# Kernel tuning notes

Measured on AMD Instinct MI355X. Metric: run time of the kernel, lower is better.

The kernel has to match this reference:

```python
import jax, jax.numpy as jnp
from jax import lax

D_MODEL = 1024
BATCH = 2
SEQ = 8192
DEPTH = 2
DEC_BATCH = 128
DEC_SEQ = 8
PAST_LEN = 2048
PAGE_SIZE = 128

N_A = DEPTH // 2
N_B = DEPTH - N_A
D_CONV = D_MODEL
CONV_W = 3
N_HEADS = 16
HEAD_DIM = D_MODEL // N_HEADS
N_KV_HEADS = 4
GROUP = N_HEADS // N_KV_HEADS
CMP_BLK = 32
CMP_STRIDE = 16
CMP_RATIO = CMP_BLK // CMP_STRIDE
CMP_HID = HEAD_DIM
SEL_BLK = 64
TOP_N = 16
WINDOW = 512
Q_BLK = 64
D_FF = ((8 * D_MODEL // 3 + 255) // 256) * 256
RMS_EPS = 1e-6
BIG = 1e9
NEG = -1e30


def rmsnorm(x, w):
    xf = x.astype(jnp.float32)
    y = xf * lax.rsqrt(jnp.mean(xf * xf, axis=-1, keepdims=True) + RMS_EPS)
    return (y * w.astype(jnp.float32)).astype(x.dtype)


def swiglu(x, w_in, w_out):
    g, u = jnp.split(x @ w_in, 2, axis=-1)
    return (jax.nn.silu(g) * u) @ w_out


def short_conv_mixer(xn, w_in, conv_w, w_out, prefix):
    b, c, u = jnp.split(xn @ w_in, 3, axis=-1)
    v = c * u
    vp = jnp.concatenate([prefix.astype(v.dtype), v], axis=1)
    T = v.shape[1]
    conv = conv_w[0] * vp[:, 0:T]
    for j in range(1, CONV_W):
        conv = conv + conv_w[j] * vp[:, j:j + T]
    return (b * conv) @ w_out, vp[:, -(CONV_W - 1):]


def masked_softmax(s, mask):
    s = jnp.where(mask, s, NEG)
    m = jnp.max(s, axis=-1, keepdims=True)
    e = jnp.where(mask, jnp.exp(s - m), 0.0)
    return e / jnp.maximum(jnp.sum(e, axis=-1, keepdims=True), 1e-30)


def shared_kv(h, kv_norm_w, kv_w):
    N, T, _ = h.shape
    return (rmsnorm(h, kv_norm_w) @ kv_w).reshape(N, T, 3, 2, N_KV_HEADS, HEAD_DIM)


def compress(kv, cmp_pe, cmp_w1, cmp_w2):
    N, L = kv.shape[:2]
    kv = jnp.pad(kv, ((0, 0), (0, (-L) % CMP_STRIDE), (0, 0), (0, 0), (0, 0)))
    C = kv.shape[1] // CMP_STRIDE
    NC = C - CMP_RATIO + 1
    chunks = kv.reshape(N, C, CMP_STRIDE, 2, N_KV_HEADS, HEAD_DIM)
    w1 = cmp_w1.reshape(2, CMP_RATIO, CMP_STRIDE, HEAD_DIM, CMP_HID)
    part = jnp.einsum('ncjkgd,krjdh->rnckgh', chunks, w1)
    pre = part[0, :, 0:NC]
    for r in range(1, CMP_RATIO):
        pre = pre + part[r, :, r:r + NC]
    pe_bias = jnp.einsum('kjd,kjdh->kh', cmp_pe, cmp_w1)
    hid = jax.nn.silu(pre + pe_bias[:, None, :])
    out = jnp.einsum('nckgh,khe->nckge', hid, cmp_w2)
    ends = jnp.arange(NC) * CMP_STRIDE + CMP_BLK - 1
    return out, ends


def sel_blocks(kv):
    N, L = kv.shape[:2]
    kv = jnp.pad(kv, ((0, 0), (0, (-L) % SEL_BLK), (0, 0), (0, 0), (0, 0)))
    kv = kv.reshape(N, -1, SEL_BLK, 2, N_KV_HEADS, HEAD_DIM)
    return jnp.moveaxis(kv, 4, 1)


def query_side(xn, w_in):
    N, T, _ = xn.shape
    proj = xn @ w_in
    q = proj[..., :N_HEADS * HEAD_DIM].reshape(N, T, N_KV_HEADS, GROUP, HEAD_DIM) * (HEAD_DIM ** -0.5)
    g = jax.nn.sigmoid(proj[..., N_HEADS * HEAD_DIM:].astype(jnp.float32)).astype(xn.dtype)
    return q, g.reshape(N, T, N_KV_HEADS, GROUP, 3)


def nsa_block(q, g, q_pos, kvc, cmp_end, kvs, kvw, kw_pos):
    N, T = q.shape[:2]
    s_c = jnp.einsum('ntgrd,ncgd->ntgrc', q, kvc[:, :, 0]).astype(jnp.float32)
    mask_c = (cmp_end[None, :] <= q_pos[:, None])[None, :, None, None, :]
    p_c = masked_softmax(s_c, mask_c)
    o_c = jnp.einsum('ntgrc,ncgd->ntgrd', p_c.astype(kvc.dtype), kvc[:, :, 1])
    NC = kvc.shape[1]
    NSEL = kvs.shape[2]
    c_start = jnp.arange(NC) * CMP_STRIDE
    s_start = jnp.arange(NSEL) * SEL_BLK
    overlap = jnp.clip(jnp.minimum(c_start[:, None] + CMP_BLK, s_start[None, :] + SEL_BLK)
                       - jnp.maximum(c_start[:, None], s_start[None, :]), 0, None)
    agg = overlap.astype(jnp.float32) / CMP_STRIDE
    imp = jnp.einsum('ntgrc,cj->ntgj', p_c, agg)
    valid = s_start[None, :] <= q_pos[:, None]
    cur = (q_pos // SEL_BLK)[:, None]
    j = jnp.arange(NSEL)[None, :]
    forced = (j == 0) | (j == cur) | (j == cur - 1)
    score = jnp.where((valid & forced)[None, :, None, :], BIG,
                      jnp.where(valid[None, :, None, :], imp, -BIG))
    _, idx = lax.top_k(score, min(TOP_N, NSEL))
    K = idx.shape[-1]
    n_ix = jnp.arange(N)[:, None, None, None]
    g_ix = jnp.arange(N_KV_HEADS)[None, None, :, None]
    sel = kvs[n_ix, g_ix, idx]
    sel = sel.reshape(N, T, N_KV_HEADS, K * SEL_BLK, 2, HEAD_DIM)
    tok = (idx[..., None] * SEL_BLK + jnp.arange(SEL_BLK)).reshape(N, T, N_KV_HEADS, K * SEL_BLK)
    mask_s = (tok <= q_pos[None, :, None, None])[:, :, :, None, :]
    s_s = jnp.einsum('ntgrd,ntgkd->ntgrk', q, sel[..., 0, :]).astype(jnp.float32)
    p_s = masked_softmax(s_s, mask_s)
    o_s = jnp.einsum('ntgrk,ntgkd->ntgrd', p_s.astype(sel.dtype), sel[..., 1, :])
    s_w = jnp.einsum('ntgrd,nkgd->ntgrk', q, kvw[:, :, 0]).astype(jnp.float32)
    mask_w = ((kw_pos[None, :] <= q_pos[:, None]) & (kw_pos[None, :] >= q_pos[:, None] - WINDOW)
              & (kw_pos[None, :] >= 0))[None, :, None, None, :]
    p_w = masked_softmax(s_w, mask_w)
    o_w = jnp.einsum('ntgrk,nkgd->ntgrd', p_w.astype(kvw.dtype), kvw[:, :, 1])
    return g[..., 0:1] * o_c + g[..., 1:2] * o_s + g[..., 2:3] * o_w


def nsa_prompt(xn, w_in, w_out, ctx):
    kvc, cmp_end, kvs, kvw = ctx
    N, T, _ = xn.shape
    q, g = query_side(xn, w_in)
    nb = T // Q_BLK
    kvw_pad = jnp.pad(kvw, ((0, 0), (WINDOW, 0), (0, 0), (0, 0), (0, 0)))

    def block(args):
        qb, gb, start = args
        q_pos = start + jnp.arange(Q_BLK)
        kw = lax.dynamic_slice_in_dim(kvw_pad, start, WINDOW + Q_BLK, axis=1)
        kw_pos = start - WINDOW + jnp.arange(WINDOW + Q_BLK)
        return nsa_block(qb, gb, q_pos, kvc, cmp_end, kvs, kw, kw_pos)

    def to_blocks(a):
        return a.reshape(N, nb, Q_BLK, *a.shape[2:]).swapaxes(0, 1)

    o = lax.map(block, (to_blocks(q), to_blocks(g), jnp.arange(nb) * Q_BLK))
    o = o.swapaxes(0, 1).reshape(N, T, N_HEADS * HEAD_DIM)
    return o @ w_out


def nsa_sample(xn, w_in, w_out, ctx):
    kvc, cmp_end, kvs, kvw, kw_pos = ctx
    N, T, _ = xn.shape
    q, g = query_side(xn, w_in)

    def step(args):
        qt, gt, pos = args
        return nsa_block(qt[:, None], gt[:, None], pos[None], kvc, cmp_end, kvs, kvw, kw_pos)[:, 0]

    o = lax.map(step, (q.swapaxes(0, 1), g.swapaxes(0, 1), PAST_LEN + jnp.arange(T)))
    o = o.swapaxes(0, 1).reshape(N, T, N_HEADS * HEAD_DIM)
    return o @ w_out


def prompt_kv_side(h, kv_norm_w, kv_w, cmp_pe, cmp_w1, cmp_w2):
    kv = shared_kv(h, kv_norm_w, kv_w)
    kvc, ends = compress(kv[:, :, 0], cmp_pe, cmp_w1, cmp_w2)
    kvs = sel_blocks(kv[:, :, 1])
    kvw = kv[:, :, 2]
    keep = min(WINDOW, h.shape[1])
    return (kvc, ends, kvs, kvw), (kv[:, :, 0], kv[:, :, 1], kvw[:, -keep:])


def sample_kv_side(h, cache_cmp_kv, cache_slc_kv, state_win_kv, page_table, kv_norm_w, kv_w, cmp_pe, cmp_w1, cmp_w2):
    N, T, _ = h.shape
    kv = shared_kv(h, kv_norm_w, kv_w)

    def past(pool):
        return pool[page_table].reshape(N, -1, 2, N_KV_HEADS, HEAD_DIM)

    full_cmp = jnp.concatenate([past(cache_cmp_kv), kv[:, :, 0]], axis=1)
    full_slc = jnp.concatenate([past(cache_slc_kv), kv[:, :, 1]], axis=1)
    kvc, ends = compress(full_cmp, cmp_pe, cmp_w1, cmp_w2)
    kvs = sel_blocks(full_slc)
    win = jnp.concatenate([state_win_kv, kv[:, :, 2]], axis=1)
    w_len = state_win_kv.shape[1]
    kw_pos = PAST_LEN - w_len + jnp.arange(w_len + T)
    keep = min(WINDOW, PAST_LEN + T)
    return (kvc, ends, kvs, win, kw_pos), (kv[:, :, 0], kv[:, :, 1], win[:, -keep:])


def trunk(x, conv_prefix, kv_side, nsa_mixer, norm_w, final_norm_w, a_in_w, a_conv_w, a_out_w,
          b_in_w, b_out_w, ffn_in_w, ffn_out_w):
    h = x
    conv_states = []
    ctx, kv_rows = None, None
    for l in range(DEPTH):
        xn = rmsnorm(h, norm_w[l, 0])
        if l < N_A:
            y, st = short_conv_mixer(xn, a_in_w[l], a_conv_w[l], a_out_w[l], conv_prefix[l])
            conv_states.append(st)
        else:
            if l == N_A:
                ctx, kv_rows = kv_side(h)
            y = nsa_mixer(xn, b_in_w[l - N_A], b_out_w[l - N_A], ctx)
        h = h + y
        h = h + swiglu(rmsnorm(h, norm_w[l, 1]), ffn_in_w[l], ffn_out_w[l])
    return rmsnorm(h, final_norm_w), jnp.stack(conv_states), kv_rows


def setup_inputs(seed: int = 0) -> dict:
    key = jax.random.key(seed)
    ks = jax.random.split(key, 24)
    f32 = jnp.float32

    def nrm(k, shape, scale):
        return jax.random.normal(k, shape, f32) * scale

    n_pages = PAST_LEN // PAGE_SIZE
    n_used = DEC_BATCH * n_pages
    n_pool = n_used + max(1, n_used // 4)
    page_table = jax.random.permutation(ks[0], n_pool)[:n_used].reshape(DEC_BATCH, n_pages).astype(jnp.int32)
    kv_row = (2, N_KV_HEADS, HEAD_DIM)
    qg = N_HEADS * HEAD_DIM + 3 * N_HEADS
    return {
        'x_prompt': nrm(ks[1], (BATCH, SEQ, D_MODEL), 1.0),
        'x_sample': nrm(ks[2], (DEC_BATCH, DEC_SEQ, D_MODEL), 1.0),
        'cache_cmp_kv': nrm(ks[3], (n_pool, PAGE_SIZE) + kv_row, 1.0),
        'cache_slc_kv': nrm(ks[4], (n_pool, PAGE_SIZE) + kv_row, 1.0),
        'state_win_kv': nrm(ks[5], (DEC_BATCH, min(WINDOW, PAST_LEN)) + kv_row, 1.0),
        'state_conv': nrm(ks[6], (N_A, DEC_BATCH, CONV_W - 1, D_CONV), 1.0),
        'page_table': page_table,
        'norm_w': 1.0 + nrm(ks[7], (DEPTH, 2, D_MODEL), 0.02),
        'final_norm_w': 1.0 + nrm(ks[8], (D_MODEL,), 0.02),
        'a_in_w': nrm(ks[9], (N_A, D_MODEL, 3 * D_CONV), D_MODEL ** -0.5),
        'a_conv_w': nrm(ks[10], (N_A, CONV_W, D_CONV), CONV_W ** -0.5),
        'a_out_w': nrm(ks[11], (N_A, D_CONV, D_MODEL), D_CONV ** -0.5),
        'b_in_w': nrm(ks[12], (N_B, D_MODEL, qg), D_MODEL ** -0.5),
        'b_out_w': nrm(ks[13], (N_B, N_HEADS * HEAD_DIM, D_MODEL), (N_HEADS * HEAD_DIM) ** -0.5),
        'kv_norm_w': 1.0 + nrm(ks[14], (D_MODEL,), 0.02),
        'kv_w': nrm(ks[15], (D_MODEL, 3 * 2 * N_KV_HEADS * HEAD_DIM), D_MODEL ** -0.5),
        'cmp_pe': nrm(ks[16], (2, CMP_BLK, HEAD_DIM), 0.1),
        'cmp_w1': nrm(ks[17], (2, CMP_BLK, HEAD_DIM, CMP_HID), (CMP_BLK * HEAD_DIM) ** -0.5),
        'cmp_w2': nrm(ks[18], (2, CMP_HID, HEAD_DIM), CMP_HID ** -0.5),
# ... rest of the reference not shown
```

## Files before the change

### kernel.hip

```cpp
#include <hip/hip_runtime.h>
#include <cstdio>
#include <cstdint>
namespace pg8 {
#define PG8_LAS __attribute__((address_space(3)))
typedef unsigned short bf16_t;
typedef short bf16x8 __attribute__((ext_vector_type(8)));
typedef float f32x4 __attribute__((ext_vector_type(4)));
typedef unsigned u32x4 __attribute__((ext_vector_type(4)));
constexpr int BM = 256, BK = 64, HALF = 128, HTB = HALF * BK * 2  , STAGE_BYTES = 8 * HTB, NXCD = 8, WGM = 8;

__host__ __device__ __forceinline__ int lds_byte(int r, int c) { const int st = (r >> 4) * 2 + (c >> 5), rr = r & 15, cc = c & 31, ob = rr * 64 + cc * 2; return st * 1024 + (ob ^ (((ob >> 9) & 1) << 5)); }
__host__ __device__ __forceinline__ void stage_rc(int b, int& R, int& C) { const int st = b / 1024, sb = b % 1024, swz = sb ^ (((sb >> 9) & 1) << 5); R = (st >> 1) * 16 + swz / 64; C = (st & 1) * 32 + (swz % 64) / 2; }
__host__ __device__ __forceinline__ int perm32(int rho) { const int n = rho >> 4, i = rho & 15; return 8 * (i >> 2) + 4 * n + (i & 3); }

struct Unit { int pm, pn; };
struct Gemm { const bf16_t* A; const bf16_t* Bt; int M, N, K; };

struct StaticOrder {
    int nM, nN, nwg, G, c;
    __host__ __device__ void init(int M, int N, int G_, int c_) { nM = M / BM; nN = N / BM; nwg = nM * nN; G = G_; c = c_; }
    __host__ __device__ bool next(int i, Unit& u) const {
        const long L = (long)i * G + c; if (L >= nwg) return false;
        int wgid = (int)L; { const int q = nwg / NXCD, r = nwg % NXCD, xcd = wgid % NXCD, off = wgid / NXCD; wgid = (xcd < r ? xcd * (q + 1) : r * (q + 1) + (xcd - r) * q) + off; }
        const int nig = WGM * nN, gid = wgid / nig, fm = gid * WGM, gsz = (nM - fm) < WGM ? (nM - fm) : WGM;
// ... 296 lines not shown
__device__ __forceinline__ unsigned xb_xcc_id() { return (unsigned)__builtin_amdgcn_s_getreg((3 << 11) | 20) & 0xFu; }
#define XB_SPIN(cond, bar) do { unsigned _sp = 0; while (cond) { __builtin_amdgcn_s_sleep(1); \
    if ((++_sp & 255u) == 0u) { if (xb_ld(&(bar)[XB_TMO])) break; if (_sp > XB_SPIN_CAP) { atomicAdd(&(bar)[XB_TMO], 1u); break; } } } } while (0)

struct XcdBarrier {
    unsigned* bar; unsigned x;
    volatile LAS unsigned* st;
};

__device__ __forceinline__ XcdBarrier xcd_barrier_post(unsigned* bar, volatile LAS unsigned* st) {
    XcdBarrier b; b.bar = bar; b.x = xb_xcc_id(); b.st = st;
    if (threadIdx.x == 0) (void)xb_add(&bar[XB_XCNT(b.x)], 1u);
    return b;
}
__device__ __forceinline__ void xcd_barrier_complete(unsigned* bar, unsigned x, unsigned& nloc, unsigned& nx) {
    const unsigned G = gridDim.x * gridDim.y * gridDim.z;
    unsigned sum, cnt, mine, sp = 0u;
    for (;;) {
        sum = 0u; cnt = 0u; mine = 0u;
#pragma unroll
        for (unsigned j = 0; j < 16; ++j) { const unsigned c = xb_ld(&bar[XB_XCNT(j)]); sum += c; cnt += (c > 0u) ? 1u : 0u; mine = (j == x) ? c : mine; }
        if (sum == G) break;
        __builtin_amdgcn_s_sleep(1);
        if ((++sp & 255u) == 0u) { if (xb_ld(&bar[XB_TMO])) break; if (sp > XB_SPIN_CAP) { atomicAdd(&bar[XB_TMO], 1u); break; } }
    }
    nloc = mine > 0u ? mine : 1u; nx = cnt > 0u ? cnt : 1u;
}

__device__ __forceinline__ void xcd_barrier(const XcdBarrier& b) {
    asm volatile("s_waitcnt vmcnt(0)" ::: "memory");
    __syncthreads();
    if (threadIdx.x == 0) {
        unsigned* bar = b.bar;
        __builtin_amdgcn_s_waitcnt(0);
        unsigned nloc = b.st[0], nx = b.st[1];
        if (nloc == 0u) { xcd_barrier_complete(bar, b.x, nloc, nx); b.st[0] = nloc; b.st[1] = nx; }
        const unsigned old = xb_add(&bar[XB_XSUB(b.x)], 1u);
        const unsigned gen = old / nloc;
        if (old + 1u == (gen + 1u) * nloc) {
            __builtin_amdgcn_fence(__ATOMIC_RELEASE, "agent");
            asm volatile("s_waitcnt vmcnt(0)" ::: "memory");
            const unsigned og = xb_add(&bar[XB_TOP], 1u);
            const unsigned tg = og / nx;
            if (og + 1u == (tg + 1u) * nx) xb_add(&bar[XB_TOPGEN], 1u);
            else XB_SPIN(xb_ld(&bar[XB_TOPGEN]) == tg, bar);
            __builtin_amdgcn_fence(__ATOMIC_ACQUIRE, "agent");
            xb_add(&bar[XB_XGEN(b.x)], 1u);
            asm volatile("s_waitcnt vmcnt(0)" ::: "memory");
        } else {
            XB_SPIN(xb_ld(&bar[XB_XGEN(b.x)]) == gen, bar);
            __builtin_amdgcn_fence(__ATOMIC_ACQUIRE, "agent");
            asm volatile("s_waitcnt vmcnt(0)" ::: "memory");
        }
    }
    __syncthreads();
}

struct Args { const float* in[21]; float* out; unsigned char* ws; int ph_lo, ph_hi; };
struct Frame {
    LAS unsigned char* lds; volatile LAS unsigned* MISC; gu32* ctl;
    int tid, lane, wave, vcu, G;
};
__device__ __forceinline__ float wave_sum(float v) {
#pragma unroll
    for (int o = 1; o < 64; o <<= 1) v += __shfl_xor(v, o);
    return v;
}
__device__ __forceinline__ void tr_item(const float* src, int ldsrc, int scol, int nvalid, const float* kscale, float cscale, bf16* dst, int K, int n0, int k0, LAS float* scr, int lane) {
    { const int c = lane & 31, kh = lane >> 5; float v[32], ks[32];
#pragma unroll
    for (int i = 0; i < 32; ++i) { v[i] = 0.f; ks[i] = 1.f; if (c < nvalid) { v[i] = src[(size_t)(k0 + 2 * i + kh) * ldsrc + scol + c]; if (kscale) ks[i] = kscale[k0 + 2 * i + kh]; } }
#pragma unroll
    for (int i = 0; i < 32; ++i) scr[(2 * i + kh) * 33 + c] = v[i] * cscale * ks[i]; }
    LDS_WAIT(); asm volatile("" ::: "memory");
    const int c = lane & 7;
#pragma unroll
    for (int j = 0; j < 4; ++j) { const int n = (lane >> 3) + 8 * j; const LAS float* s = scr + (8 * c) * 33 + n;
        v4u o; o.x = pk2(s[0 * 33], s[1 * 33]); o.y = pk2(s[2 * 33], s[3 * 33]); o.z = pk2(s[4 * 33], s[5 * 33]); o.w = pk2(s[6 * 33], s[7 * 33]);
        *(GAS v4u*)(dst + (size_t)(n0 + n) * K + k0 + 8 * c) = o; }
    LDS_WAIT(); asm volatile("" ::: "memory");
}
enum { I_XP = 0, I_XS, I_CCMP, I_CSLC, I_SWIN, I_SCONV, I_PT, I_NORMW, I_FNORMW, I_AIN, I_ACONV, I_AOUT, I_BIN, I_BOUT, I_KVNORM, I_KVW, I_PE, I_W1, I_W2, I_FIN, I_FOUT };

__device__ __forceinline__ void p0_prologue(Frame& F, const Args& A) {
    unsigned char* ws = A.ws;
    LAS float* scr = (LAS float*)(F.lds + RING_OFF + F.wave * 16384);
    const int gw = F.vcu * NWAVES + F.wave, NGW = F.G * NWAVES;
    const float* normw = A.in[I_NORMW];
    constexpr int IT_AIN = (NAIN / 32) * (DM / 64), IT_SQ = (DM / 32) * (DM / 64), IT_FIN = (NFF / 32) * (DM / 64), IT_FOUT = (DM / 32) * (DFF / 64), IT_KVQ = (NKVQ / 32) * (DM / 64),
                  IT_W1 = 2 * (64 / 32) * (2048 / 64), IT_W2 = 2 * 2;
    constexpr int NITEMS = IT_AIN + 2 * IT_SQ + 2 * IT_FIN + 2 * IT_FOUT + IT_KVQ + IT_W1 + IT_W2;
    for (int it = gw; it < NITEMS; it += NGW) {
        int r = it;
        if (r < IT_AIN) { const int ng = r / 16, kb = r % 16, n0 = ng * 32, pn = n0 >> 8, w = n0 & 255;
            const int scol = pn < 8 ? (w < 128 ? 1024 + pn * 128 + w : 2048 + pn * 128 + (w - 128)) : (pn - 8) * 256 + w;
            tr_item(A.in[I_AIN], NAIN, scol, 32, normw, 1.f, (bf16*)(ws + WS_WAIN), DM, n0, kb * 64, scr, F.lane); continue; } r -= IT_AIN;
        if (r < IT_SQ) { const int ng = r / 16, kb = r % 16; tr_item(A.in[I_AOUT], DM, ng * 32, 32, nullptr, 1.f, (bf16*)(ws + WS_WAOUT), DM, ng * 32, kb * 64, scr, F.lane); continue; } r -= IT_SQ;
        if (r < IT_SQ) { const int ng = r / 16, kb = r % 16; tr_item(A.in[I_BOUT], DM, ng * 32, 32, nullptr, 1.f, (bf16*)(ws + WS_WBOUT), DM, ng * 32, kb * 64, scr, F.lane); continue; } r -= IT_SQ;
        if (r < 2 * IT_FIN) { const int l = r / IT_FIN, q = r % IT_FIN, ng = q / 16, kb = q % 16, n0 = ng * 32, pn = n0 >> 8, w = n0 & 255;
            const int scol = w < 128 ? pn * 128 + w : DFF + pn * 128 + (w - 128);
            tr_item(A.in[I_FIN] + (size_t)l * DM * NFF, NFF, scol, 32, normw + (l * 2 + 1) * DM, 1.f, (bf16*)(ws + (l ? WS_WFIN1 : WS_WFIN0)), DM, n0, kb * 64, scr, F.lane); continue; } r -= 2 * IT_FIN;
        if (r < 2 * IT_FOUT) { const int l = r / IT_FOUT, q = r % IT_FOUT, ng = q / 44, kb = q % 44;
            tr_item(A.in[I_FOUT] + (size_t)l * DFF * DM, DM, ng * 32, 32, nullptr, 1.f, (bf16*)(ws + (l ? WS_WFOUT1 : WS_WFOUT0)), DFF, ng * 32, kb * 64, scr, F.lane); continue; } r -= 2 * IT_FOUT;
        if (r < IT_KVQ) { const int ng = r / 16, kb = r % 16, n0 = ng * 32; bf16* dst = (bf16*)(ws + WS_WKVQ);
            if (n0 < NKV) tr_item(A.in[I_KVW], NKV, n0, 32, A.in[I_KVNORM], 1.f, dst, DM, n0, kb * 64, scr, F.lane);
            else if (n0 < NKV + 1024) tr_item(A.in[I_BIN], 1072, n0 - NKV, 32, normw + 2 * DM, QSCALE, dst, DM, n0, kb * 64, scr, F.lane);
            else { const int g0 = n0 - (NKV + 1024); const int nv = g0 >= 48 ? 0 : (48 - g0 < 32 ? 48 - g0 : 32);
                tr_item(A.in[I_BIN], 1072, 1024 + (nv ? g0 : 0), nv, normw + 2 * DM, 1.f, dst, DM, n0, kb * 64, scr, F.lane); }
            continue; } r -= IT_KVQ;
        if (r < IT_W1) { const int k = r / 64, q = r % 64, ng = q / 32, kb = q % 32;
            tr_item(A.in[I_W1] + (size_t)k * 2048 * 64, 64, ng * 32, 32, nullptr, 1.f, (bf16*)(ws + WS_W1T) + (size_t)k * 64 * 2048, 2048, ng * 32, kb * 64, scr, F.lane); continue; } r -= IT_W1;
        { const int k = r / 2, ng = r % 2;
            tr_item(A.in[I_W2] + (size_t)k * 64 * 64, 64, ng * 32, 32, nullptr, 1.f, (bf16*)(ws + WS_W2T) + (size_t)k * 64 * 64, 64, ng * 32, 0, scr, F.lane); }
    }
    for (int o = gw; o < 128; o += NGW) { const int k = o >> 6, h = o & 63; const float* pe = A.in[I_PE] + (size_t)k * 2048; const float* w1 = A.in[I_W1] + (size_t)k * 2048 * 64 + h;
        float s = 0.f; for (int i = F.lane; i < 2048; i += 64) s += pe[i] * w1[(size_t)i * 64];
        s = wave_sum(s); if (F.lane == 0) ((float*)(ws + WS_PEB))[o] = s; }
    for (int m0 = 2 * gw; m0 < MT; m0 += 2 * NGW) {
        f32x4 v[2][4]; float s[2];
#pragma unroll
        for (int r = 0; r < 2; ++r) { const int m = m0 + r; const float* xrow = m < MP ? A.in[I_XP] + (size_t)m * DM : A.in[I_XS] + (size_t)(m - MP) * DM;
            const GAS f32x4* xr = (const GAS f32x4*)xrow + F.lane;
#pragma unroll
            for (int j = 0; j < 4; ++j) v[r][j] = xr[64 * j]; }
#pragma unroll
        for (int r = 0; r < 2; ++r) { const int m = m0 + r; s[r] = 0.f;
#pragma unroll
            for (int j = 0; j < 4; ++j) s[r] += (v[r][j].x * v[r][j].x + v[r][j].y * v[r][j].y) + (v[r][j].z * v[r][j].z + v[r][j].w * v[r][j].w);
            s[r] = wave_sum(s[r]);
            GAS v2u* o8 = (GAS v2u*)((bf16*)(ws + WS_XB) + (size_t)m * DM) + F.lane;
#pragma unroll
            for (int j = 0; j < 4; ++j) { v2u wv; wv.x = pk2(v[r][j].x, v[r][j].y); wv.y = pk2(v[r][j].z, v[r][j].w); o8[64 * j] = wv; }
            if (F.lane == 0) ((float*)(ws + WS_RSTD0))[m] = __builtin_amdgcn_rsqf(s[r] * (1.0f / DM) + RMS_EPS); }
    }
}
__device__ __forceinline__ void p_wincopy(Frame& F, const Args& A, int cu_lo, int cu_cnt) {
    const int cu = (int)blockIdx.x - cu_lo; if (cu < 0 || cu >= cu_cnt) return;
    const GAS f32x4* src = (const GAS f32x4*)A.in[I_SWIN]; GAS f32x4* dst = (GAS f32x4*)(A.out + O_WINS);
    const size_t per = (size_t)504 * 128, total = (size_t)NBS * per; const size_t gt = (size_t)cu * 512 + F.tid, GT_ = (size_t)cu_cnt * 512;
    for (size_t i = gt; i < total; i += 4 * GT_) { f32x4 v[4];
#pragma unroll
        for (int j = 0; j < 4; ++j) { const size_t ii = i + j * GT_; if (ii < total) { const size_t n = ii / per, rem = ii % per; v[j] = __builtin_nontemporal_load(src + n * (512 * 128) + 8 * 128 + rem); } }
#pragma unroll
        for (int j = 0; j < 4; ++j) { const size_t ii = i + j * GT_; if (ii < total) { const size_t n = ii / per, rem = ii % per; __builtin_nontemporal_store(v[j], dst + n * (512 * 128) + rem); } } }
}
__device__ __forceinline__ void p2_conv(Frame& F, const Args& A, int row_lo, int row_hi, int cu_lo, int cu_cnt) {
    unsigned char* ws = A.ws; const bf16* VB = (const bf16*)(ws + WS_VB); const bf16* BB = (const bf16*)(ws + WS_BB); bf16* Z = (bf16*)(ws + WS_Z);
    const float* cw = A.in[I_ACONV]; const float* sc = A.in[I_SCONV];
    const int cu = (int)blockIdx.x - cu_lo; if (cu < 0 || cu >= cu_cnt) return;
    const size_t gt = (size_t)cu * 512 + F.tid, GT_ = (size_t)cu_cnt * 512, total = (size_t)(row_hi - row_lo) * 128;
    const int c8 = (int)(gt & 127) * 8;
    float cw0[8], cw1[8], cw2[8];
#pragma unroll
    for (int e = 0; e < 8; ++e) { cw0[e] = cw[c8 + e]; cw1[e] = cw[DM + c8 + e]; cw2[e] = cw[2 * DM + c8 + e]; }
    for (size_t i = gt; i < total; i += GT_) {
        const int row = row_lo + (int)(i >> 7); int t, tlen; const float* pre = nullptr;
        if (row < MP) { t = row & (TP - 1); tlen = TP; } else { const int rs = row - MP; t = rs & 7; tlen = TS; pre = sc + (size_t)(rs >> 3) * 2 * DM; }
        const v4u vb = *(const GAS v4u*)(BB + (size_t)row * DM + c8), v2 = *(const GAS v4u*)(VB + (size_t)row * DM + c8);
        float f1[8], f0[8];
        if (t >= 1) { const v4u q = *(const GAS v4u*)(VB + (size_t)(row - 1) * DM + c8);
#pragma unroll
            for (int e = 0; e < 4; ++e) { f1[2 * e] = bf2f(q[e] & 0xffffu); f1[2 * e + 1] = bf2f(q[e] >> 16); } }
        else {
#pragma unroll
            for (int e = 0; e < 8; ++e) f1[e] = pre ? pre[DM + c8 + e] : 0.f; }
        if (t >= 2) { const v4u q = *(const GAS v4u*)(VB + (size_t)(row - 2) * DM + c8);
#pragma unroll
            for (int e = 0; e < 4; ++e) { f0[2 * e] = bf2f(q[e] & 0xffffu); f0[2 * e + 1] = bf2f(q[e] >> 16); } }
        else {
#pragma unroll
            for (int e = 0; e < 8; ++e) f0[e] = pre ? pre[(size_t)t * DM + c8 + e] : 0.f; }
        float z[8], vv[8];
#pragma unroll
        for (int e = 0; e < 4; ++e) { vv[2 * e] = bf2f(v2[e] & 0xffffu); vv[2 * e + 1] = bf2f(v2[e] >> 16); }
#pragma unroll
        for (int e = 0; e < 8; ++e) { const float b = bf2f((vb[e >> 1] >> ((e & 1) * 16)) & 0xffffu);
            z[e] = b * (cw0[e] * f0[e] + cw1[e] * f1[e] + cw2[e] * vv[e]); }
        v4u o; o.x = pk2(z[0], z[1]); o.y = pk2(z[2], z[3]); o.z = pk2(z[4], z[5]); o.w = pk2(z[6], z[7]);
        *(GAS v4u*)(Z + (size_t)row * DM + c8) = o;
        if (t >= tlen - 2) { float* dst = row < MP ? A.out + O_CONVP + ((size_t)(row >> 13) * 2 + (t - (tlen - 2))) * DM + c8
                                                  : A.out + O_CONVS + ((size_t)((row - MP) >> 3) * 2 + (t - (tlen - 2))) * DM + c8;
#pragma unroll
            for (int e = 0; e < 8; ++e) dst[e] = vv[e]; }
    }
}
__device__ __forceinline__ void p_final(Frame& F, const Args& A, int row_lo, int row_hi, int cu_lo, int cu_cnt) {
    const bf16* HB = (const bf16*)(A.ws + WS_HB); const GAS f32x4* fw = (const GAS f32x4*)A.in[I_FNORMW];
    const int cu = (int)blockIdx.x - cu_lo; if (cu < 0 || cu >= cu_cnt) return;
    const int gw = cu * NWAVES + F.wave, NGW = cu_cnt * NWAVES;
    f32x4 w[4];
#pragma unroll
    for (int j = 0; j < 4; ++j) w[j] = fw[4 * F.lane + j];
    for (int m = row_lo + gw; m < row_hi; m += NGW) {
        const GAS v4u* xr = (const GAS v4u*)(HB + (size_t)m * DM) + 2 * F.lane; const v4u a = xr[0], b = xr[1]; f32x4 v[4]; float s = 0.f;
        v[0] = (f32x4){bf2f(a.x & 0xffffu), bf2f(a.x >> 16), bf2f(a.y & 0xffffu), bf2f(a.y >> 16)}; v[1] = (f32x4){bf2f(a.z & 0xffffu), bf2f(a.z >> 16), bf2f(a.w & 0xffffu), bf2f(a.w >> 16)};
        v[2] = (f32x4){bf2f(b.x & 0xffffu), bf2f(b.x >> 16), bf2f(b.y & 0xffffu), bf2f(b.y >> 16)}; v[3] = (f32x4){bf2f(b.z & 0xffffu), bf2f(b.z >> 16), bf2f(b.w & 0xffffu), bf2f(b.w >> 16)};
#pragma unroll
        for (int j = 0; j < 4; ++j) s += (v[j].x * v[j].x + v[j].y * v[j].y) + (v[j].z * v[j].z + v[j].w * v[j].w);
        const float r = __builtin_amdgcn_rsqf(wave_sum(s) * (1.0f / DM) + RMS_EPS);
        GAS f32x4* o = (GAS f32x4*)(A.out + (m < MP ? O_YP + (size_t)m * DM : O_YS + (size_t)(m - MP) * DM)) + 4 * F.lane;
#pragma unroll
// ... 596 lines not shown
#pragma unroll
    for (int c = 0; c < 2; ++c)
#pragma unroll
        for (int d = 0; d < 4; ++d)
#pragma unroll
            for (int r = 0; r < 4; ++r) OL[(F.wave * 32 + (c * 4 + d) * 4 + r) * 64 + lane] = st.o[c][d][r];
    WSYNC();
#pragma unroll
    for (int k = 0; k < 2; ++k) { const int p = 2 * sp + k, c = p >> 2, d = p & 3;
#pragma unroll
        for (int r = 0; r < 4; ++r) fin[k][r] = GT[(rowbase + 4 * c + lq) * 48 + g * 12 + r * 3 + 0] * OL[(F.wave * 32 + (c * 4 + d) * 4 + r) * 64 + lane]; }
    }
    unsigned mysel[2][2] = {{0u, 0u}, {0u, 0u}};
    if (valid) {
    WSYNC();
    unsigned selw[8][2];
#pragma unroll
    for (int t8 = 0; t8 < 8; ++t8) { unsigned long long s0, s1; const float v0 = lane < 33 ? IMP[t8 * 40 + lane] : 0.f; select_blocks(v0, 0.f, 32, lane, s0, s1); selw[t8][0] = (unsigned)s0; selw[t8][1] = (unsigned)(s0 >> 32); }
#pragma unroll
    for (int c = 0; c < 2; ++c)
#pragma unroll
        for (int i = 0; i < 2; ++i) { const int tt = l15 >> 2; const unsigned a0 = selw[4 * c + 0][i], a1 = selw[4 * c + 1][i], a2 = selw[4 * c + 2][i], a3 = selw[4 * c + 3][i];
            mysel[c][i] = tt == 0 ? a0 : tt == 1 ? a1 : tt == 2 ? a2 : a3; }
    }
    __syncthreads();
    if (valid) {
        att_init(st);
        const float* cache = A.in[I_CSLC]; int lo2[2] = {0, 0}, hi2[2] = {tl[0], tl[1]};
        P8sRegs R;
        { const int pg = ptab[n * NPAGE + (sp >> 2)]; const float* kp = cache + ((size_t)pg * PAGE + (sp & 3) * 32) * 512 + g * 64; p8s_load_f32(R, kp, kp + 256, lane); }
        for (int hb = sp; hb < 64; hb += 4) {
            WSYNC(); p8s_store_f32(R, kt, vt, lane);
            if (hb + 4 < 64) { const int h2 = hb + 4, pg = ptab[n * NPAGE + (h2 >> 2)]; const float* kp = cache + ((size_t)pg * PAGE + (h2 & 3) * 32) * 512 + g * 64; p8s_load_f32(R, kp, kp + 256, lane); }
            WSYNC();
            const int jb = hb >> 1; float bias[2];
#pragma unroll
            for (int c = 0; c < 2; ++c) bias[c] = (((jb < 32 ? mysel[c][0] : mysel[c][1]) >> (jb & 31)) & 1u) ? 0.f : S_NEG;
            wave_block<2, 0>(kt, vt, qf, st, bias, on, false, lo2, hi2, lane, nullptr, 0, 0);
        }
        if (sp == 0) {
            WSYNC(); { const bf16* kp = KVB + rowbase * NKV + 512 + g * 64; p8s_stage_bf16(kp, kp + 256, NKV, 8, kt, vt, lane); } WSYNC();
            wave_block<2, 0>(kt, vt, qf, st, zb, on, true, lo2, hi2, lane, nullptr, 0, 0);
        }
        publish();
    }
    __syncthreads();
    if (valid) merge(1);
    __syncthreads();
    if (valid) {
        att_init(st);
        const float* sw = A.in[I_SWIN] + (size_t)n * 512 * 512 + g * 64;
        P8sRegs R;
        p8s_load_f32(R, sw + (size_t)sp * 32 * 512, sw + (size_t)sp * 32 * 512 + 256, lane);
        for (int hb = sp; hb < 16; hb += 4) {
            WSYNC(); p8s_store_f32(R, kt, vt, lane);
            if (hb + 4 < 16) p8s_load_f32(R, sw + (size_t)(hb + 4) * 32 * 512, sw + (size_t)(hb + 4) * 32 * 512 + 256, lane);
            WSYNC();
            int lo2[2], hi2[2];
#pragma unroll
            for (int c = 0; c < 2; ++c) { lo2[c] = tl[c] - 32 * hb; hi2[c] = 512 + tl[c] - 32 * hb; }
            wave_block<2, 0>(kt, vt, qf, st, zb, on, hb == 0, lo2, hi2, lane, nullptr, 0, 0);
        }
        if (sp == 0) {
            WSYNC(); { const bf16* kp = KVB + rowbase * NKV + 1024 + g * 64; p8s_stage_bf16(kp, kp + 256, NKV, 8, kt, vt, lane); } WSYNC();
            int lo2[2], hi2[2];
#pragma unroll
            for (int c = 0; c < 2; ++c) { lo2[c] = tl[c] - 512; hi2[c] = tl[c]; }
            wave_block<2, 0>(kt, vt, qf, st, zb, on, true, lo2, hi2, lane, nullptr, 0, 0);
        }
        publish();
    }
    __syncthreads();
    if (valid) { merge(2);
#pragma unroll
        for (int k = 0; k < 2; ++k) { const int p = 2 * sp + k, c = p >> 2, d = p & 3;
#pragma unroll
            for (int r = 0; r < 4; ++r) O[(rowbase + 4 * c + lq) * DM + g * 256 + r * 64 + d * 16 + l15] = (bf16)f2bf(fin[k][r]); } }
    __syncthreads();
#undef WSYNC
}
__device__ __forceinline__ void p8_attention(Frame& F, const Args& A) {
    for (int ub = 2 * F.vcu; ub < NBS * 4; ub += 2 * F.G) { const int u = ub + (F.wave >> 2); p8_sample_pair(F, A, u < NBS * 4 ? u : 0, u < NBS * 4); }
    __syncthreads();
    for (;;) {
        if (F.tid == 0) F.MISC[16] = __hip_atomic_fetch_add((unsigned*)(F.ctl + CW_Q8), 1u, __ATOMIC_RELAXED, __HIP_MEMORY_SCOPE_AGENT);
        __syncthreads();
        const int u = (int)F.MISC[16];
        __syncthreads();
        if (u >= NBP * 128 * 4) break;
        const int qb = 127 - (u >> 3), b = (u >> 2) & 1, g = u & 3; p8_prompt_unit(F, A, b, qb, g);
    }
}
constexpr int N_PHASES = 15;
__global__ void __launch_bounds__(NWAVES * 64, 2) yoco_fwd(Args args) {
    extern __shared__ __attribute__((aligned(16))) unsigned char lds[];
    Frame F;
    F.lds = (LAS unsigned char*)lds; F.MISC = (volatile LAS unsigned*)(F.lds + MISC_OFF);
    F.tid = threadIdx.x; F.lane = F.tid & 63; F.wave = __builtin_amdgcn_readfirstlane(F.tid >> 6);
    F.G = gridDim.x; { const int bx = blockIdx.x; F.vcu = (F.G % 8 == 0) ? (bx % 8) * (F.G / 8) + bx / 8 : bx; }
    unsigned char* ws = args.ws;
    F.ctl = (gu32*)(ws + WS_CTL);
    for (int u = F.tid; u < (LDS_BYTES - LDSCTL_OFF) / 4; u += NWAVES * 64) ((LAS unsigned*)(F.lds + LDSCTL_OFF))[u] = 0u;
    __syncthreads();
    const int lo = args.ph_lo, hi = args.ph_hi;
    const bool multi = (hi - lo) > 1;
    XcdBarrier bar; bar.bar = (unsigned*)(F.ctl + CW_BAR); bar.x = 0; bar.st = nullptr;
    if (multi) bar = xcd_barrier_post((unsigned*)(F.ctl + CW_BAR), F.MISC + 8);
#define IN(k) (lo <= (k) && (k) < hi)
#define SEAM(k) do { if (IN(k) && IN((k) + 1)) xcd_barrier(bar); } while (0)
    bf16* const XB = (bf16*)(ws + WS_XB); bf16* const BBp = (bf16*)(ws + WS_BB); bf16* const VBp = (bf16*)(ws + WS_VB); bf16* const Zp = (bf16*)(ws + WS_Z);
    float* const Hp = (float*)(ws + WS_H); bf16* const HBp = (bf16*)(ws + WS_HB); bf16* const ACTp = (bf16*)(ws + WS_ACT); bf16* const KVBp = (bf16*)(ws + WS_KVB);
    bf16* const QBp = (bf16*)(ws + WS_QB); bf16* const Op = (bf16*)(ws + WS_O); float* const GTp = (float*)(ws + WS_GT);
    float* const SSQ = (float*)(ws + WS_SSQ); constexpr size_t SSQ_STRIDE = (size_t)MT * 16;
    const int c = (int)blockIdx.x;

    const bf16* const WAIN = (const bf16*)(ws + WS_WAIN); const bf16* const WAOUT = (const bf16*)(ws + WS_WAOUT); const bf16* const WKVQ = (const bf16*)(ws + WS_WKVQ); const bf16* const WBOUT = (const bf16*)(ws + WS_WBOUT);
    float* const SSQ0 = SSQ, * const SSQ1 = SSQ + SSQ_STRIDE, * const SSQ2 = SSQ + 2 * SSQ_STRIDE;
#define GEMM(EPI, E, SCH, S, Ap, Wp, N_, K_) pg8::gemm_phase<pg8::EPI, pg8::SCH, PG8_ALIGN, PG8_SP2>(F.lds + RING_OFF, pg8::Gemm{Ap, Wp, MT, N_, K_}, S, E)
    if (IN(0)) { p0_prologue(F, args); }
    SEAM(0);
    if (IN(1)) { pg8::StaticOrder S; S.init(MP, NAIN, F.G, c); pg8::EpiAin E{VBp, BBp, (const float*)(ws + WS_RSTD0)}; GEMM(EpiAin, E, StaticOrder, S, XB, WAIN, NAIN, DM); }
    SEAM(1);
    if (IN(2)) { if (c < 48) { pg8::SubOrder S; S.init(64, 4, 12, 48, c); pg8::EpiAin E{VBp, BBp, (const float*)(ws + WS_RSTD0)}; GEMM(EpiAin, E, SubOrder, S, XB, WAIN, NAIN, DM); }
                 else p2_conv(F, args, 0, MP, 48, F.G - 48); }
    SEAM(2);
    if (IN(3)) { { pg8::StaticOrder S; S.init(MP, DM, F.G, c); pg8::EpiRes E{XB, HBp, SSQ0}; GEMM(EpiRes, E, StaticOrder, S, Zp, WAOUT, DM, DM); }
                 p2_conv(F, args, MP, MT, 0, F.G); }
    SEAM(3);
    if (IN(4)) { if (c >= 240) { pg8::SubOrder S; S.init(64, 4, 4, 16, c - 240); pg8::EpiRes E{XB, HBp, SSQ0}; GEMM(EpiRes, E, SubOrder, S, Zp, WAOUT, DM, DM); }
                 { pg8::StaticOrder S; S.init(MP, NFF, F.G, c); pg8::EpiFfn E{ACTp, SSQ0}; GEMM(EpiFfn, E, StaticOrder, S, HBp, (const bf16*)(ws + WS_WFIN0), NFF, DM); } }
    SEAM(4);
    if (IN(5)) { { pg8::StaticOrder S; S.init(MP, DM, F.G, c); pg8::EpiRes E{HBp, HBp, SSQ1}; GEMM(EpiRes, E, StaticOrder, S, ACTp, (const bf16*)(ws + WS_WFOUT0), DM, DFF); }
                 if (c < 88) { pg8::SubOrder S; S.init(64, 4, 22, 88, c); pg8::EpiFfn E{ACTp, SSQ0}; GEMM(EpiFfn, E, SubOrder, S, HBp, (const bf16*)(ws + WS_WFIN0), NFF, DM); } }
    SEAM(5);
    if (IN(6)) { pg8::EpiKvq EK{KVBp, QBp, GTp, SSQ1, args.out + O_CMPP, args.out + O_CMPS, args.out + O_SLCP, args.out + O_SLCS, args.out + O_WINP, args.out + O_WINS};
                 if (c >= 240) { pg8::SubOrder S; S.init(64, 4, 4, 16, c - 240); pg8::EpiRes E{HBp, HBp, SSQ1}; GEMM(EpiRes, E, SubOrder, S, ACTp, (const bf16*)(ws + WS_WFOUT0), DM, DFF); }
                 else { pg8::StaticOrder S; S.init(MP, NKVQ, 240, c); GEMM(EpiKvq, EK, StaticOrder, S, HBp, WKVQ, NKVQ, DM); } }
    SEAM(6);
    if (IN(7)) { if (c < 44) { pg8::SubOrder S; S.init(64, 4, 11, 44, c); pg8::EpiKvq EK{KVBp, QBp, GTp, SSQ1, args.out + O_CMPP, args.out + O_CMPS, args.out + O_SLCP, args.out + O_SLCS, args.out + O_WINP, args.out + O_WINS};
                     GEMM(EpiKvq, EK, SubOrder, S, HBp, WKVQ, NKVQ, DM); }
                 p7_compress(F, args, 0, 1); p7_compress(F, args, 1, 4096); }
    SEAM(7);
    if (IN(9)) { p8_attention(F, args); }
    SEAM(9);
    if (IN(10)) { pg8::StaticOrder S; S.init(MP, DM, F.G, c); pg8::EpiRes E{HBp, HBp, SSQ2}; GEMM(EpiRes, E, StaticOrder, S, Op, WBOUT, DM, DM); }
    SEAM(10);
    if (IN(11)) { if (c >= 240) { pg8::SubOrder S; S.init(64, 4, 4, 16, c - 240); pg8::EpiRes E{HBp, HBp, SSQ2}; GEMM(EpiRes, E, SubOrder, S, Op, WBOUT, DM, DM); }
                  { pg8::StaticOrder S; S.init(MP, NFF, F.G, c); pg8::EpiFfn E{ACTp, SSQ2}; GEMM(EpiFfn, E, StaticOrder, S, HBp, (const bf16*)(ws + WS_WFIN1), NFF, DM); } }
    SEAM(11);
    if (IN(12)) { { pg8::StaticOrder S; S.init(MP, DM, F.G, c); pg8::EpiRes E{HBp, HBp, nullptr}; GEMM(EpiRes, E, StaticOrder, S, ACTp, (const bf16*)(ws + WS_WFOUT1), DM, DFF); }
                  if (c < 88) { pg8::SubOrder S; S.init(64, 4, 22, 88, c); pg8::EpiFfn E{ACTp, SSQ2}; GEMM(EpiFfn, E, SubOrder, S, HBp, (const bf16*)(ws + WS_WFIN1), NFF, DM); } }
    SEAM(12);
    if (IN(13)) { if (c >= 240) { pg8::SubOrder S; S.init(64, 4, 4, 16, c - 240); pg8::EpiRes E{HBp, HBp, nullptr}; GEMM(EpiRes, E, SubOrder, S, ACTp, (const bf16*)(ws + WS_WFOUT1), DM, DFF); }
                  else { p_final(F, args, 0, MP, 0, 240); p_wincopy(F, args, 0, 240); } }
    SEAM(13);
    if (IN(14)) { p_final(F, args, MP, MT, 0, F.G); }
#undef GEMM
#undef IN
#undef SEAM
}

#ifndef MK_PER_PHASE
#define MK_PER_PHASE 0
#endif
extern "C" void kernel_launch(void* const* d_in, const int* in_sizes, int n_in, void* d_out, int out_size, void* d_ws, size_t ws_size, hipStream_t stream) {
    static int grid = 0;
    if (grid == 0) {
        if (n_in != 21 || out_size != (int)O_END || ws_size < WS_END) { fprintf(stderr, "kernel_launch: unexpected shapes (n_in %d out %d ws %zu)\n", n_in, out_size, ws_size); grid = -1; return; }
        int dev = 0, cus = 0, per_cu = 0;
        if (hipGetDevice(&dev) != hipSuccess || hipDeviceGetAttribute(&cus, hipDeviceAttributeMultiprocessorCount, dev) != hipSuccess) { grid = -1; return; }
        if (hipFuncSetAttribute((const void*)yoco_fwd, hipFuncAttributeMaxDynamicSharedMemorySize, LDS_BYTES) != hipSuccess) { fprintf(stderr, "kernel_launch: hipFuncSetAttribute failed\n"); grid = -1; return; }
        if (hipOccupancyMaxActiveBlocksPerMultiprocessor(&per_cu, (const void*)yoco_fwd, NWAVES * 64, LDS_BYTES) != hipSuccess || per_cu < 1) { fprintf(stderr, "kernel_launch: occupancy query says %d\n", per_cu); }
        (void)hipGetLastError();
        grid = cus;
    }
    if (grid < 0) return;
    if (hipMemsetAsync((char*)d_ws + WS_CTL, 0, CTL_ZERO_BYTES, stream) != hipSuccess) return;
    Args a{};
    for (int i = 0; i < 21; ++i) a.in[i] = (const float*)d_in[i];
    a.out = (float*)d_out; a.ws = (unsigned char*)d_ws;
#if MK_PER_PHASE
    for (int p = 0; p < N_PHASES; ++p) { a.ph_lo = p; a.ph_hi = p + 1; hipLaunchKernelGGL(yoco_fwd, dim3(grid), dim3(NWAVES * 64), LDS_BYTES, stream, a); }
#else
    a.ph_lo = 0; a.ph_hi = N_PHASES; hipLaunchKernelGGL(yoco_fwd, dim3(grid), dim3(NWAVES * 64), LDS_BYTES, stream, a);
#endif
}
```

Measured before the change: 1.993 ms.

## Split weight prologue and defer layer-1 weight prep onto idle CUs in phase 5

The weight transpose/prep prologue is split into two parts. Part 0 (layer-0 weights and input row norms) still runs up front. Part 1 (layer-1 FFN, B-out, KV/Q, compression weights and PE bias) now runs on CUs 88 and up during phase 5, which would otherwise sit idle while the tail FFN GEMM runs on CUs below 88. This takes that work off the critical-path prologue. Separately, the attention work-queue atomic is fetched one unit ahead so its latency overlaps the current unit's compute. The risks are load imbalance in phase 5, and correctness if block index and virtual CU index differ.

```diff
diff --git a/kernel.hip b/kernel.hip
--- a/kernel.hip
+++ b/kernel.hip
@@ -402,26 +402,28 @@
 }
 enum { I_XP = 0, I_XS, I_CCMP, I_CSLC, I_SWIN, I_SCONV, I_PT, I_NORMW, I_FNORMW, I_AIN, I_ACONV, I_AOUT, I_BIN, I_BOUT, I_KVNORM, I_KVW, I_PE, I_W1, I_W2, I_FIN, I_FOUT };
 
-__device__ __forceinline__ void p0_prologue(Frame& F, const Args& A) {
+__device__ __forceinline__ void p0_prologue(Frame& F, const Args& A, int part, int cu_lo, int cu_cnt) {
     unsigned char* ws = A.ws;
     LAS float* scr = (LAS float*)(F.lds + RING_OFF + F.wave * 16384);
-    const int gw = F.vcu * NWAVES + F.wave, NGW = F.G * NWAVES;
+    const int cu = (int)blockIdx.x - cu_lo; if (cu < 0 || cu >= cu_cnt) return;
+    const int gw = cu * NWAVES + F.wave, NGW = cu_cnt * NWAVES;
     const float* normw = A.in[I_NORMW];
     constexpr int IT_AIN = (NAIN / 32) * (DM / 64), IT_SQ = (DM / 32) * (DM / 64), IT_FIN = (NFF / 32) * (DM / 64), IT_FOUT = (DM / 32) * (DFF / 64), IT_KVQ = (NKVQ / 32) * (DM / 64),
                   IT_W1 = 2 * (64 / 32) * (2048 / 64), IT_W2 = 2 * 2;
     constexpr int NITEMS = IT_AIN + 2 * IT_SQ + 2 * IT_FIN + 2 * IT_FOUT + IT_KVQ + IT_W1 + IT_W2;
     for (int it = gw; it < NITEMS; it += NGW) {
         int r = it;
-        if (r < IT_AIN) { const int ng = r / 16, kb = r % 16, n0 = ng * 32, pn = n0 >> 8, w = n0 & 255;
+        if (r < IT_AIN) { if (part != 0) continue; const int ng = r / 16, kb = r % 16, n0 = ng * 32, pn = n0 >> 8, w = n0 & 255;
             const int scol = pn < 8 ? (w < 128 ? 1024 + pn * 128 + w : 2048 + pn * 128 + (w - 128)) : (pn - 8) * 256 + w;
             tr_item(A.in[I_AIN], NAIN, scol, 32, normw, 1.f, (bf16*)(ws + WS_WAIN), DM, n0, kb * 64, scr, F.lane); continue; } r -= IT_AIN;
-        if (r < IT_SQ) { const int ng = r / 16, kb = r % 16; tr_item(A.in[I_AOUT], DM, ng * 32, 32, nullptr, 1.f, (bf16*)(ws + WS_WAOUT), DM, ng * 32, kb * 64, scr, F.lane); continue; } r -= IT_SQ;
-        if (r < IT_SQ) { const int ng = r / 16, kb = r % 16; tr_item(A.in[I_BOUT], DM, ng * 32, 32, nullptr, 1.f, (bf16*)(ws + WS_WBOUT), DM, ng * 32, kb * 64, scr, F.lane); continue; } r -= IT_SQ;
-        if (r < 2 * IT_FIN) { const int l = r / IT_FIN, q = r % IT_FIN, ng = q / 16, kb = q % 16, n0 = ng * 32, pn = n0 >> 8, w = n0 & 255;
+        if (r < IT_SQ) { if (part != 0) continue; const int ng = r / 16, kb = r % 16; tr_item(A.in[I_AOUT], DM, ng * 32, 32, nullptr, 1.f, (bf16*)(ws + WS_WAOUT), DM, ng * 32, kb * 64, scr, F.lane); continue; } r -= IT_SQ;
+        if (r < IT_SQ) { if (part != 1) continue; const int ng = r / 16, kb = r % 16; tr_item(A.in[I_BOUT], DM, ng * 32, 32, nullptr, 1.f, (bf16*)(ws + WS_WBOUT), DM, ng * 32, kb * 64, scr, F.lane); continue; } r -= IT_SQ;
+        if (r < 2 * IT_FIN) { const int l = r / IT_FIN; if (l != part) continue; const int q = r % IT_FIN, ng = q / 16, kb = q % 16, n0 = ng * 32, pn = n0 >> 8, w = n0 & 255;
             const int scol = w < 128 ? pn * 128 + w : DFF + pn * 128 + (w - 128);
             tr_item(A.in[I_FIN] + (size_t)l * DM * NFF, NFF, scol, 32, normw + (l * 2 + 1) * DM, 1.f, (bf16*)(ws + (l ? WS_WFIN1 : WS_WFIN0)), DM, n0, kb * 64, scr, F.lane); continue; } r -= 2 * IT_FIN;
-        if (r < 2 * IT_FOUT) { const int l = r / IT_FOUT, q = r % IT_FOUT, ng = q / 44, kb = q % 44;
+        if (r < 2 * IT_FOUT) { const int l = r / IT_FOUT; if (l != part) continue; const int q = r % IT_FOUT, ng = q / 44, kb = q % 44;
             tr_item(A.in[I_FOUT] + (size_t)l * DFF * DM, DM, ng * 32, 32, nullptr, 1.f, (bf16*)(ws + (l ? WS_WFOUT1 : WS_WFOUT0)), DFF, ng * 32, kb * 64, scr, F.lane); continue; } r -= 2 * IT_FOUT;
+        if (part != 1) continue;
         if (r < IT_KVQ) { const int ng = r / 16, kb = r % 16, n0 = ng * 32; bf16* dst = (bf16*)(ws + WS_WKVQ);
             if (n0 < NKV) tr_item(A.in[I_KVW], NKV, n0, 32, A.in[I_KVNORM], 1.f, dst, DM, n0, kb * 64, scr, F.lane);
             else if (n0 < NKV + 1024) tr_item(A.in[I_BIN], 1072, n0 - NKV, 32, normw + 2 * DM, QSCALE, dst, DM, n0, kb * 64, scr, F.lane);
@@ -433,10 +435,10 @@
         { const int k = r / 2, ng = r % 2;
             tr_item(A.in[I_W2] + (size_t)k * 64 * 64, 64, ng * 32, 32, nullptr, 1.f, (bf16*)(ws + WS_W2T) + (size_t)k * 64 * 64, 64, ng * 32, 0, scr, F.lane); }
     }
-    for (int o = gw; o < 128; o += NGW) { const int k = o >> 6, h = o & 63; const float* pe = A.in[I_PE] + (size_t)k * 2048; const float* w1 = A.in[I_W1] + (size_t)k * 2048 * 64 + h;
+    if (part == 1) for (int o = gw; o < 128; o += NGW) { const int k = o >> 6, h = o & 63; const float* pe = A.in[I_PE] + (size_t)k * 2048; const float* w1 = A.in[I_W1] + (size_t)k * 2048 * 64 + h;
         float s = 0.f; for (int i = F.lane; i < 2048; i += 64) s += pe[i] * w1[(size_t)i * 64];
         s = wave_sum(s); if (F.lane == 0) ((float*)(ws + WS_PEB))[o] = s; }
-    for (int m0 = 2 * gw; m0 < MT; m0 += 2 * NGW) {
+    if (part == 0) for (int m0 = 2 * gw; m0 < MT; m0 += 2 * NGW) {
         f32x4 v[2][4]; float s[2];
 #pragma unroll
         for (int r = 0; r < 2; ++r) { const int m = m0 + r; const float* xrow = m < MP ? A.in[I_XP] + (size_t)m * DM : A.in[I_XS] + (size_t)(m - MP) * DM;
@@ -1199,12 +1201,15 @@
 __device__ __forceinline__ void p8_attention(Frame& F, const Args& A) {
     for (int ub = 2 * F.vcu; ub < NBS * 4; ub += 2 * F.G) { const int u = ub + (F.wave >> 2); p8_sample_pair(F, A, u < NBS * 4 ? u : 0, u < NBS * 4); }
     __syncthreads();
+    unsigned tk = 0u;
+    if (F.tid == 0) tk = __hip_atomic_fetch_add((unsigned*)(F.ctl + CW_Q8), 1u, __ATOMIC_RELAXED, __HIP_MEMORY_SCOPE_AGENT);
     for (;;) {
-        if (F.tid == 0) F.MISC[16] = __hip_atomic_fetch_add((unsigned*)(F.ctl + CW_Q8), 1u, __ATOMIC_RELAXED, __HIP_MEMORY_SCOPE_AGENT);
+        if (F.tid == 0) F.MISC[16] = tk;
         __syncthreads();
         const int u = (int)F.MISC[16];
         __syncthreads();
         if (u >= NBP * 128 * 4) break;
+        if (F.tid == 0) tk = __hip_atomic_fetch_add((unsigned*)(F.ctl + CW_Q8), 1u, __ATOMIC_RELAXED, __HIP_MEMORY_SCOPE_AGENT);
         const int qb = 127 - (u >> 3), b = (u >> 2) & 1, g = u & 3; p8_prompt_unit(F, A, b, qb, g);
     }
 }
@@ -1234,7 +1239,7 @@
     const bf16* const WAIN = (const bf16*)(ws + WS_WAIN); const bf16* const WAOUT = (const bf16*)(ws + WS_WAOUT); const bf16* const WKVQ = (const bf16*)(ws + WS_WKVQ); const bf16* const WBOUT = (const bf16*)(ws + WS_WBOUT);
     float* const SSQ0 = SSQ, * const SSQ1 = SSQ + SSQ_STRIDE, * const SSQ2 = SSQ + 2 * SSQ_STRIDE;
 #define GEMM(EPI, E, SCH, S, Ap, Wp, N_, K_) pg8::gemm_phase<pg8::EPI, pg8::SCH, PG8_ALIGN, PG8_SP2>(F.lds + RING_OFF, pg8::Gemm{Ap, Wp, MT, N_, K_}, S, E)
-    if (IN(0)) { p0_prologue(F, args); }
+    if (IN(0)) { p0_prologue(F, args, 0, 0, F.G); }
     SEAM(0);
     if (IN(1)) { pg8::StaticOrder S; S.init(MP, NAIN, F.G, c); pg8::EpiAin E{VBp, BBp, (const float*)(ws + WS_RSTD0)}; GEMM(EpiAin, E, StaticOrder, S, XB, WAIN, NAIN, DM); }
     SEAM(1);
@@ -1248,7 +1253,8 @@
                  { pg8::StaticOrder S; S.init(MP, NFF, F.G, c); pg8::EpiFfn E{ACTp, SSQ0}; GEMM(EpiFfn, E, StaticOrder, S, HBp, (const bf16*)(ws + WS_WFIN0), NFF, DM); } }
     SEAM(4);
     if (IN(5)) { { pg8::StaticOrder S; S.init(MP, DM, F.G, c); pg8::EpiRes E{HBp, HBp, SSQ1}; GEMM(EpiRes, E, StaticOrder, S, ACTp, (const bf16*)(ws + WS_WFOUT0), DM, DFF); }
-                 if (c < 88) { pg8::SubOrder S; S.init(64, 4, 22, 88, c); pg8::EpiFfn E{ACTp, SSQ0}; GEMM(EpiFfn, E, SubOrder, S, HBp, (const bf16*)(ws + WS_WFIN0), NFF, DM); } }
+                 if (c < 88) { pg8::SubOrder S; S.init(64, 4, 22, 88, c); pg8::EpiFfn E{ACTp, SSQ0}; GEMM(EpiFfn, E, SubOrder, S, HBp, (const bf16*)(ws + WS_WFIN0), NFF, DM); }
+                 else p0_prologue(F, args, 1, 88, F.G - 88); }
     SEAM(5);
     if (IN(6)) { pg8::EpiKvq EK{KVBp, QBp, GTp, SSQ1, args.out + O_CMPP, args.out + O_CMPS, args.out + O_SLCP, args.out + O_SLCS, args.out + O_WINP, args.out + O_WINS};
                  if (c >= 240) { pg8::SubOrder S; S.init(64, 4, 4, 16, c - 240); pg8::EpiRes E{HBp, HBp, SSQ1}; GEMM(EpiRes, E, SubOrder, S, ACTp, (const bf16*)(ws + WS_WFOUT0), DM, DFF); }
```

Measured after the change: 1.933 ms. 1.03x faster.
